# Performance work log

Hardware: AMD Instinct MI355X
Metric: run time of the kernel (lower is better)

## Reference

```python
import jax, jax.numpy as jnp
from jax import lax
import numpy as np

D_MODEL = 1024
BATCH = 8
SEQ = 8192
DEPTH = 2

GRID_W = 64
CTX_LEN = 256
N_BRANCH = 3
GLA_HEADS = 4
GLA_DK = 64
GLA_DV = 128
GLA_GATE_RANK = 16
GLA_GATE_NORM = 16.0
GLA_CHUNK = 64
MLA_HEADS = 8
MLA_Q_LORA = 256
MLA_KV_LORA = 128
MLA_NOPE = 64
MLA_ROPE = 32
MLA_DV = 64
ROPE_THETA = 10000.0
ROPE_FREQS = MLA_ROPE // 4
Q_BLOCK = 128
SC_W = 512
D_FF = 2816
NORM_EPS = 1e-6
IN_SIZES = (GLA_HEADS * GLA_DK, GLA_HEADS * GLA_DK, GLA_HEADS * GLA_DV, GLA_HEADS * GLA_DV,
            2 * GLA_GATE_RANK, MLA_Q_LORA, MLA_KV_LORA, MLA_ROPE, SC_W, SC_W, SC_W,
            N_BRANCH * D_MODEL)
IN_W = sum(IN_SIZES)


def rms_norm(x, g):
    xf = x.astype(jnp.float32)
    y = xf * lax.rsqrt(jnp.mean(xf * xf, axis=-1, keepdims=True) + NORM_EPS)
    return (y * g).astype(x.dtype)


def modulate(h, shift, scale):
    return h * (1.0 + scale) + shift


def flip(t):
    return jnp.flip(t, axis=1)


def split_proj(p):
    idx = np.cumsum(IN_SIZES)[:-1].tolist()
    return jnp.split(p, idx, axis=-1)


def dwconv3(u, w):
    L = u.shape[1]
    up = jnp.pad(u, ((0, 0), (1, 1), (0, 0)))
    return up[:, 0:L] * w[0] + up[:, 1:L + 1] * w[1] + up[:, 2:L + 2] * w[2]


def axial_rope(rows):
    row = jnp.repeat(jnp.arange(rows, dtype=jnp.float32), GRID_W)
    col = jnp.tile(jnp.arange(GRID_W, dtype=jnp.float32), rows)
    inv = ROPE_THETA ** (-jnp.arange(ROPE_FREQS, dtype=jnp.float32) / ROPE_FREQS)
    ang = jnp.stack([row[:, None] * inv, col[:, None] * inv], axis=1)
    return jnp.cos(ang), jnp.sin(ang)


def apply_rope(x, cos, sin):
    xr = x.reshape(x.shape[:-1] + (2, 2, ROPE_FREQS)).astype(jnp.float32)
    x0, x1 = xr[..., 0, :], xr[..., 1, :]
    out = jnp.stack([x0 * cos - x1 * sin, x1 * cos + x0 * sin], axis=-2)
    return out.reshape(x.shape).astype(x.dtype)


def gla_heads(t, dh):
    return t.reshape(t.shape[0], t.shape[1], GLA_HEADS, dh)


def gla_log_decay(lr, w2, b2):
    z = (lr @ w2 + b2).astype(jnp.float32)
    return gla_heads(jax.nn.log_sigmoid(z) / GLA_GATE_NORM, GLA_DK)


def gla_chunked(q, k, v, log_a, s0):
    B, L, H, DK = q.shape
    DV = v.shape[-1]
    nc = L // GLA_CHUNK
    to_chunks = lambda t: t.reshape(B, nc, GLA_CHUNK, H, t.shape[-1])
    qc, kc, vc = to_chunks(q), to_chunks(k), to_chunks(v)
    b = jnp.cumsum(to_chunks(log_a).astype(jnp.float32), axis=2)
    b_last = b[:, :, -1:]
    q_in = qc * jnp.exp(b)
    k_in = kc * jnp.exp(-b)
    k_st = kc * jnp.exp(b_last - b)
    lower = jnp.tril(jnp.ones((GLA_CHUNK, GLA_CHUNK), dtype=bool))
    a_intra = jnp.where(lower, jnp.einsum('bnihd,bnjhd->bnhij', q_in, k_in), 0.0)
    o_intra = jnp.einsum('bnhij,bnjhv->bnihv', a_intra, vc)
    u = jnp.einsum('bnjhd,bnjhv->bnhdv', k_st, vc)
    decay = jnp.exp(b_last[:, :, 0])

    def step(s, xs):
        q_n, d_n, u_n = xs
        o_n = jnp.einsum('bihd,bhdv->bihv', q_n, s)
        return d_n[..., None] * s + u_n, o_n

    s_fin, o_inter = lax.scan(step, s0.astype(jnp.float32),
                              (q_in.swapaxes(0, 1), decay.swapaxes(0, 1), u.swapaxes(0, 1)))
    o = o_intra + o_inter.swapaxes(0, 1)
    return o.reshape(B, L, H, DV).astype(v.dtype), s_fin


def gla_final_state(k, v, log_a):
    b = jnp.cumsum(log_a.astype(jnp.float32), axis=1)
    return jnp.einsum('blhd,blhv->bhdv', k * jnp.exp(b[:, -1:] - b), v)


def gla_branch(q_a, k_a, v_a, r_a, alr, lp, s_f0, s_b0):
    B, L = q_a.shape[:2]
    q = gla_heads(q_a, GLA_DK) * GLA_DK ** -0.5
    k = gla_heads(k_a, GLA_DK)
    v = gla_heads(v_a, GLA_DV)
    lr_f, lr_b = jnp.split(alr, 2, axis=-1)
    la_f = gla_log_decay(lr_f, lp['w_gk2'][0], lp['b_gk2'][0])
    la_b = gla_log_decay(lr_b, lp['w_gk2'][1], lp['b_gk2'][1])
    o_f, _ = gla_chunked(q, k, v, la_f, s_f0)
    o_b, _ = gla_chunked(flip(q), flip(k), flip(v), flip(la_b), s_b0)
    o = rms_norm(o_f + flip(o_b), lp['gla_norm_g'].reshape(GLA_HEADS, GLA_DV))
    return (o.reshape(B, L, GLA_HEADS * GLA_DV) * jax.nn.silu(r_a)) @ lp['w_br_a']


def mla_q(cq, lp, rope):
    B, L = cq.shape[:2]
    q = (rms_norm(cq, lp['mla_q_norm_g']) @ lp['w_uq']).reshape(B, L, MLA_HEADS, MLA_NOPE + MLA_ROPE)
    if rope is not None:
        q_rope = apply_rope(q[..., MLA_NOPE:], rope[0][:, None], rope[1][:, None])
        q = jnp.concatenate([q[..., :MLA_NOPE], q_rope], axis=-1)
    return q * (MLA_NOPE + MLA_ROPE) ** -0.5


def mla_kv(ckv, kr, lp, rope):
    B, L = ckv.shape[:2]
    kv = (rms_norm(ckv, lp['mla_kv_norm_g']) @ lp['w_ukv']).reshape(B, L, MLA_HEADS, MLA_NOPE + MLA_DV)
    k_nope, v = kv[..., :MLA_NOPE], kv[..., MLA_NOPE:]
    if rope is not None:
        kr = apply_rope(kr, rope[0], rope[1])
    k_rope = jnp.broadcast_to(kr[:, :, None, :], (B, L, MLA_HEADS, MLA_ROPE))
    return jnp.concatenate([k_nope, k_rope], axis=-1), v


def softmax_attend(q, k, v):
    s = jnp.einsum('bqhd,bkhd->bhqk', q, k).astype(jnp.float32)
    p = jax.nn.softmax(s, axis=-1).astype(v.dtype)
    return jnp.einsum('bhqk,bkhv->bqhv', p, v)


def blocked_attend(q, k, v):
    B, L, H, Dq = q.shape
    qb = q.reshape(B, L // Q_BLOCK, Q_BLOCK, H, Dq).swapaxes(0, 1)
    o = lax.map(lambda qq: softmax_attend(qq, k, v), qb)
    return o.swapaxes(0, 1).reshape(B, L, H, v.shape[-1])


def short_conv_branch(sb, sc, sx, lp):
    return (sb * dwconv3(sc * sx, lp['sc_w'])) @ lp['w_br_c']


def merge_branches(y_a, y_b, y_c, gates, lp):
    g_a, g_b, g_c = jnp.split(jax.nn.sigmoid(gates), N_BRANCH, axis=-1)
    return (g_a * y_a + g_b * y_b + g_c * y_c) @ lp['w_o']


def context_memory(proj_c, lp):
    _, k_a, v_a, _, alr, _, ckv, kr, _, _, _, _ = split_proj(proj_c)
    k = gla_heads(k_a, GLA_DK)
    v = gla_heads(v_a, GLA_DV)
    lr_f, lr_b = jnp.split(alr, 2, axis=-1)
    s_f = gla_final_state(k, v, gla_log_decay(lr_f, lp['w_gk2'][0], lp['b_gk2'][0]))
    s_b = gla_final_state(flip(k), flip(v), flip(gla_log_decay(lr_b, lp['w_gk2'][1], lp['b_gk2'][1])))
    k_m, v_m = mla_kv(ckv, kr, lp, None)
    return (k_m, v_m, s_f, s_b)


def latent_mixers(proj, lp, rope, mem):
    k_ctx, v_ctx, s_f, s_b = mem
    q_a, k_a, v_a, r_a, alr, cq, ckv, kr, sb, sc, sx, gates = split_proj(proj)
    y_a = gla_branch(q_a, k_a, v_a, r_a, alr, lp, s_f, s_b)
    q = mla_q(cq, lp, rope)
    k, v = mla_kv(ckv, kr, lp, rope)
    o = blocked_attend(q, jnp.concatenate([k, k_ctx], axis=1), jnp.concatenate([v, v_ctx], axis=1))
    y_b = o.reshape(o.shape[0], o.shape[1], MLA_HEADS * MLA_DV) @ lp['w_br_b']
    y_c = short_conv_branch(sb, sc, sx, lp)
    return merge_branches(y_a, y_b, y_c, gates, lp)


def context_mixers(proj_c, lp, mem):
    k_ctx, v_ctx, _, _ = mem
    q_a, k_a, v_a, r_a, alr, cq, _, _, sb, sc, sx, gates = split_proj(proj_c)
    zero = jnp.zeros((proj_c.shape[0], GLA_HEADS, GLA_DK, GLA_DV), jnp.float32)
    y_a = gla_branch(q_a, k_a, v_a, r_a, alr, lp, zero, zero)
    o = softmax_attend(mla_q(cq, lp, None), k_ctx, v_ctx)
    y_b = o.reshape(o.shape[0], o.shape[1], MLA_HEADS * MLA_DV) @ lp['w_br_b']
    y_c = short_conv_branch(sb, sc, sx, lp)
    return merge_branches(y_a, y_b, y_c, gates, lp)


def conv_ffn(h, lp):
    g = dwconv3(h @ lp['w_ffn_gate'], lp['ffn_conv_w']) + lp['ffn_conv_b']
    return (jax.nn.silu(g) * (h @ lp['w_ffn_up'])) @ lp['w_ffn_down']


def setup_inputs(seed: int = 0) -> dict:
    key = jax.random.key(seed)
    ks = iter(jax.random.split(key, 32))

    def nrm(shape, scale):
        return jax.random.normal(next(ks), shape, jnp.float32) * scale

    def gain(shape):
        return 1.0 + nrm(shape, 0.05)

    L = DEPTH
    D = D_MODEL
    return {
        'x': nrm((BATCH, SEQ, D), 1.0),
        'c': nrm((BATCH, D), 1.0),
        'ctx': nrm((BATCH, CTX_LEN, D), 1.0),
        'c_ctx': nrm((D,), 1.0),
        'w_ada': nrm((L, D, 6 * D), 0.5 * D ** -0.5),
        'b_ada': nrm((L, 6 * D), 0.02),
        'norm1_g': gain((L, D)),
        'w_in': nrm((L, D, IN_W), D ** -0.5),
        'w_gk2': nrm((L, 2, GLA_GATE_RANK, GLA_HEADS * GLA_DK), GLA_GATE_RANK ** -0.5),
        'b_gk2': nrm((L, 2, GLA_HEADS * GLA_DK), 0.1),
        'gla_norm_g': gain((L, GLA_HEADS * GLA_DV)),
        'mla_q_norm_g': gain((L, MLA_Q_LORA)),
        'w_uq': nrm((L, MLA_Q_LORA, MLA_HEADS * (MLA_NOPE + MLA_ROPE)), MLA_Q_LORA ** -0.5),
        'mla_kv_norm_g': gain((L, MLA_KV_LORA)),
        'w_ukv': nrm((L, MLA_KV_LORA, MLA_HEADS * (MLA_NOPE + MLA_DV)), MLA_KV_LORA ** -0.5),
        'sc_w': nrm((L, 3, SC_W), 3 ** -0.5),
        'w_br_a': nrm((L, GLA_HEADS * GLA_DV, D), (GLA_HEADS * GLA_DV) ** -0.5),
        'w_br_b': nrm((L, MLA_HEADS * MLA_DV, D), (MLA_HEADS * MLA_DV) ** -0.5),
        'w_br_c': nrm((L, SC_W, D), SC_W ** -0.5),
        'w_o': nrm((L, D, D), D ** -0.5),
        'norm2_g': gain((L, D)),
        'w_ffn_gate': nrm((L, D, D_FF), D ** -0.5),
        'w_ffn_up': nrm((L, D, D_FF), D ** -0.5),
        'ffn_conv_w': nrm((L, 3, D_FF), 3 ** -0.5),
        'ffn_conv_b': nrm((L, D_FF), 0.02),
        'w_ffn_down': nrm((L, D_FF, D), D_FF ** -0.5),
        'final_norm_g': gain((D,)),
    }


def reference(x, c, ctx, c_ctx, w_ada, b_ada, norm1_g, w_in, w_gk2, b_gk2, gla_norm_g,
              mla_q_norm_g, w_uq, mla_kv_norm_g, w_ukv, sc_w, w_br_a, w_br_b, w_br_c, w_o,
              norm2_g, w_ffn_gate, w_ffn_up, ffn_conv_w, ffn_conv_b, w_ffn_down, final_norm_g):
    rows = x.shape[1] // GRID_W
    rope = axial_rope(rows)
    xc = ctx
    for l in range(DEPTH):
        last = l == DEPTH - 1
        lp = {
            'w_gk2': w_gk2[l], 'b_gk2': b_gk2[l], 'gla_norm_g': gla_norm_g[l],
            'mla_q_norm_g': mla_q_norm_g[l], 'w_uq': w_uq[l],
            'mla_kv_norm_g': mla_kv_norm_g[l], 'w_ukv': w_ukv[l], 'sc_w': sc_w[l],
            'w_br_a': w_br_a[l], 'w_br_b': w_br_b[l], 'w_br_c': w_br_c[l], 'w_o': w_o[l],
            'w_ffn_gate': w_ffn_gate[l], 'w_ffn_up': w_ffn_up[l], 'ffn_conv_w': ffn_conv_w[l],
            'ffn_conv_b': ffn_conv_b[l], 'w_ffn_down': w_ffn_down[l],
        }
        mod = jax.nn.silu(c) @ w_ada[l] + b_ada[l]
        mod_c = jax.nn.silu(c_ctx) @ w_ada[l] + b_ada[l]
        sh1, sc1, g1, sh2, sc2, g2 = jnp.split(mod[:, None, :], 6, axis=-1)
# ... rest of the reference not shown
```

## Files before the change

### kernel.hip

```cpp
#include <hip/hip_runtime.h>
#include <hip/hip_cooperative_groups.h>
#include <cstdio>
#include <cstdint>
namespace cg = cooperative_groups;

typedef unsigned short u16;
typedef __attribute__((ext_vector_type(8))) short bf16x8;
typedef __attribute__((ext_vector_type(4))) float f32x4;
typedef __attribute__((ext_vector_type(16))) float f32x16;

#ifndef SINGLE_LAUNCH
#define SINGLE_LAUNCH 1
#endif

constexpr int DM = 1024, SEQ = 8192, CTXL = 256, NBATCH = 8, INW = 6592, INWP = 6656, DFF = 2816;
constexpr int C_QA = 0, C_KA = 256, C_VA = 512, C_RA = 1024, C_ALR = 1536, C_CQ = 1568, C_CKV = 1824,
              C_KR = 1952, C_SB = 1984, C_SC = 2496, C_SX = 3008, C_GATE = 3520;
constexpr int NKEY = SEQ + CTXL;
constexpr int NCHUNK = NKEY / 64;
constexpr float EPS = 1e-6f;
constexpr int LDS_BYTES = 65536 + 256;
constexpr int SLOT_OFF = 65536;
constexpr int NPH_PER = 11;
constexpr int NBG = 4;
// ... 80 lines not shown
__device__ __forceinline__ void st_nt(void* p, float4 v) { f32x4 t = {v.x, v.y, v.z, v.w}; __builtin_nontemporal_store(t, (f32x4*)p); }
__device__ __forceinline__ float silu_f(float x) { return x / (1.f + __expf(-x)); }
__device__ __forceinline__ float sigmoid_f(float x) { return 1.f / (1.f + __expf(-x)); }

__device__ __forceinline__ void rowinfo(int r, int NB, int& bl, int& pos, int& isctx) {
  const int nl = NB * SEQ;
  if (r < nl) { bl = r >> 13; pos = r & (SEQ - 1); isctx = 0; }
  else { const int rc = r - nl; bl = rc >> 8; pos = rc & (CTXL - 1); isctx = 1; }
}
__device__ __forceinline__ int chunk_row(int bl, int cidx, int NB) {
  return cidx < 128 ? bl * SEQ + cidx * 64 : NB * SEQ + bl * CTXL + (cidx - 128) * 64;
}

template <class CntF, class BodyF>
__device__ __forceinline__ void run_q8(int* ctr8, CntF cntf, BodyF body) {
  volatile int* slot = (volatile int*)(smem + SLOT_OFF);
  int q = blockIdx.x & 7, tries = 0, item;
  __syncthreads();
  if (threadIdx.x == 0) {
    int v = atomicAdd(&ctr8[q], 1);
    while (v >= cntf(q) && tries < 8) { q = (q + 1) & 7; ++tries; if (tries < 8) v = atomicAdd(&ctr8[q], 1); }
    slot[0] = (tries < 8) ? v : -1; slot[1] = q; slot[2] = tries;
  }
  __syncthreads();
  item = slot[0]; q = slot[1]; tries = slot[2];
  while (item >= 0) {
    int nxt = 0;
    if (threadIdx.x == 0) nxt = atomicAdd(&ctr8[q], 1);
    body(q, item);
    __syncthreads();
    if (threadIdx.x == 0) {
      int qq = q, t = tries;
      while (nxt >= cntf(qq) && t < 8) { qq = (qq + 1) & 7; ++t; if (t < 8) nxt = atomicAdd(&ctr8[qq], 1); }
      slot[0] = (t < 8) ? nxt : -1; slot[1] = qq; slot[2] = t;
    }
    __syncthreads();
    item = slot[0]; q = slot[1]; tries = slot[2];
  }
}
#define QA_CNT(N) [=](int q_) { return ((N) - q_ + 7) >> 3; }
#define QA_ID(q_, j_) ((j_) * 8 + (q_))

__device__ __forceinline__ int opaque_tid() {
  int t = threadIdx.x;
  asm volatile("" : "+v"(t));
  return t;
}
#define TIDX opaque_tid()
template <int M>
__device__ __forceinline__ float xor_lane(float v) {
  if constexpr (M == 32) {
    const unsigned u = __float_as_uint(v);
    const auto sw = __builtin_amdgcn_permlane32_swap(u, u, false, false);
    const int lane = __builtin_amdgcn_mbcnt_hi(~0u, __builtin_amdgcn_mbcnt_lo(~0u, 0u));
    return __uint_as_float(lane < 32 ? sw[1] : sw[0]);
  } else {
    return __uint_as_float((unsigned)__builtin_amdgcn_ds_swizzle((int)__float_as_uint(v), 0x1f | (M << 10)));
  }
}
__device__ __forceinline__ float wave_sum(float v) {
  v += xor_lane<32>(v); v += xor_lane<16>(v); v += xor_lane<8>(v);
  v += xor_lane<4>(v); v += xor_lane<2>(v); v += xor_lane<1>(v);
  return v;
}

__device__ __forceinline__ int lds_byte(int r, int c) {
  const int st = (r >> 4) * 2 + (c >> 5), rr = r & 15, cc = c & 31, ob = rr * 64 + cc * 2;
  return st * 1024 + (ob ^ (((ob >> 9) & 1) << 5));
}
__device__ __forceinline__ void stage_rc(int b, int& R, int& C) {
  const int st = b >> 10, sb = b & 1023, swz = sb ^ (((sb >> 9) & 1) << 5);
  R = (st >> 1) * 16 + (swz >> 6); C = (st & 1) * 32 + ((swz & 63) >> 1);
}

__device__ __forceinline__ void glds16(const void* g, void* l) {
  __builtin_amdgcn_global_load_lds((const __attribute__((address_space(1))) unsigned*)g,
                                   (__attribute__((address_space(3))) unsigned*)l, 16, 0, 0);
}

template <int NWI>
__device__ __forceinline__ void gemm_core(const u16* __restrict__ X, int ldx, const u16* __restrict__ W, int ldw,
                                          int K, f32x4 (&acc)[NWI][4]) {
  const int tid = TIDX, lane = tid & 63, wid = tid >> 6;
  const int wr = wid >> 1, wc = wid & 1, fr = lane & 15, fq = lane >> 4;
#pragma unroll
  for (int a = 0; a < NWI; ++a)
#pragma unroll
    for (int b = 0; b < 4; ++b) acc[a][b] = f32x4{0.f, 0.f, 0.f, 0.f};
  const int srow = tid >> 3, schunk = (tid & 7) ^ ((tid >> 4) & 7);
  const u16* xg = X + (size_t)srow * ldx + schunk * 8;
  const u16* wg = W + (size_t)srow * ldw + schunk * 8;
  const int xs = 32 * ldx, ws_ = 32 * ldw;
  const int g = fr >> 1;
  const int lo0 = fr * 128 + ((fq ^ g) << 4), lo1 = fr * 128 + (((fq ^ g) ^ 4) << 4);
  const char* xb = smem + wr * 8192;
  const char* wb = smem + 16384 + wc * (NWI * 2048);
  char* sdst = smem + tid * 16;
  const int nt = K >> 6;
  __syncthreads();
#pragma unroll
  for (int i = 0; i < 4; ++i) {
    glds16(xg + i * xs, sdst + i * 4096);
    if (i < NWI) glds16(wg + i * ws_, sdst + 16384 + i * 4096);
  }
  for (int kt = 0; kt < nt; ++kt) {
    asm volatile("s_waitcnt vmcnt(0)" ::: "memory");
    __syncthreads();
    const int cb = (kt & 1) * 32768;
// ... 76 lines not shown
  const int b = g * NBG + bl;
  if (from_input) return isctx ? p.in[2] + ((size_t)b * CTXL + pos) * DM : p.in[0] + ((size_t)b * SEQ + pos) * DM;
  return isctx ? p.xc + ((size_t)b * CTXL + pos) * DM : p.out + ((size_t)b * SEQ + pos) * DM;
}
__device__ __forceinline__ int mod_index(const Params& p, int g, int r) {
  int bl, pos, isctx; rowinfo(r, NBG, bl, pos, isctx);
  return isctx ? 8 : g * NBG + bl;
}

__device__ void conv_tile4(const float* __restrict__ src, int K, int N, u16* __restrict__ dst,
                           const float* __restrict__ scale, int ktile, int ngrp) {
  float* tile = (float*)smem;
  const int tid = TIDX;
  const int k0 = ktile * 64;
  const int kk = tid >> 4, n4 = (tid & 15) * 4;
  float4 v[4][4];
  float sc[4];
#pragma unroll
  for (int i = 0; i < 4; ++i) sc[i] = scale ? scale[k0 + kk + 16 * i] : 1.f;
#pragma unroll
  for (int t = 0; t < 4; ++t) {
    const int n0 = (ngrp * 4 + t) * 64;
#pragma unroll
    for (int i = 0; i < 4; ++i) {
      v[t][i] = make_float4(0.f, 0.f, 0.f, 0.f);
      if (n0 < N) v[t][i] = *(const float4*)(src + (size_t)(k0 + kk + 16 * i) * N + n0 + n4);
    }
  }
  const int nn = tid >> 3, k8 = (tid & 7) * 8;
#pragma unroll
  for (int t = 0; t < 4; ++t) {
    const int n0 = (ngrp * 4 + t) * 64;
    __syncthreads();
#pragma unroll
    for (int i = 0; i < 4; ++i) {
      const int k = kk + 16 * i;
      tile[k * 65 + n4 + 0] = v[t][i].x * sc[i]; tile[k * 65 + n4 + 1] = v[t][i].y * sc[i];
      tile[k * 65 + n4 + 2] = v[t][i].z * sc[i]; tile[k * 65 + n4 + 3] = v[t][i].w * sc[i];
    }
    __syncthreads();
#pragma unroll
    for (int i = 0; i < 2; ++i) {
      const int n = nn + 32 * i;
      uint4 o;
      o.x = pack2(tile[(k8 + 0) * 65 + n], tile[(k8 + 1) * 65 + n]);
      o.y = pack2(tile[(k8 + 2) * 65 + n], tile[(k8 + 3) * 65 + n]);
      o.z = pack2(tile[(k8 + 4) * 65 + n], tile[(k8 + 5) * 65 + n]);
      o.w = pack2(tile[(k8 + 6) * 65 + n], tile[(k8 + 7) * 65 + n]);
      *(uint4*)(dst + (size_t)(n0 + n) * K + k0 + k8) = o;
    }
  }
}

__device__ void sincos_d(double a, double& s, double& c) {
  const double k = rint(a * 0.6366197723675814);
  double r = fma(-k, 1.5707963267948966, a);
  r = fma(-k, 6.123233995736766e-17, r);
  const int q = ((int)k) & 3;
  const double r2 = r * r;
  const double sp = r * (1.0 + r2 * (-1.0 / 6 + r2 * (1.0 / 120 + r2 * (-1.0 / 5040 + r2 * (1.0 / 362880 + r2 * (-1.0 / 39916800 + r2 * (1.0 / 6227020800.0)))))));
  const double cp = 1.0 + r2 * (-0.5 + r2 * (1.0 / 24 + r2 * (-1.0 / 720 + r2 * (1.0 / 40320 + r2 * (-1.0 / 3628800 + r2 * (1.0 / 479001600.0 + r2 * (-1.0 / 87178291200.0)))))));
  s = (q == 0) ? sp : (q == 1) ? cp : (q == 2) ? -sp : -cp;
  c = (q == 0) ? cp : (q == 1) ? -sp : (q == 2) ? -cp : sp;
}

constexpr int CV_WIN = 0, CV_UQ = 416, CV_UKV = 428, CV_BRA = 436, CV_BRB = 468, CV_BRC = 500,
              CV_WO = 532, CV_GATE = 596, CV_UP = 772, CV_DN = 948, CV_LAYER = 1124;
constexpr int P0_CONV = 2 * CV_LAYER, P0_ADA = 2 * 192, P0_TOTAL = P0_CONV + P0_ADA + 1;

__device__ __forceinline__ void conv_item(const Params& p, int ci) {
  const int l = ci / CV_LAYER, j = ci % CV_LAYER;
  u16* wl = p.wt + (size_t)l * W_LAYER;
  if (j < CV_UQ)       { const int jj = j - CV_WIN;  conv_tile4(p.in[7] + (size_t)l * 1024 * INW, 1024, INW, wl + W_IN, nullptr, jj / 26, jj % 26); }
  else if (j < CV_UKV) { const int jj = j - CV_UQ;   conv_tile4(p.in[12] + (size_t)l * 256 * 768, 256, 768, wl + W_UQ, p.in[11] + l * 256, jj / 3, jj % 3); }
  else if (j < CV_BRA) { const int jj = j - CV_UKV;  conv_tile4(p.in[14] + (size_t)l * 128 * 1024, 128, 1024, wl + W_UKV, p.in[13] + l * 128, jj / 4, jj % 4); }
  else if (j < CV_BRB) { const int jj = j - CV_BRA;  conv_tile4(p.in[16] + (size_t)l * 512 * 1024, 512, 1024, wl + W_BRA, nullptr, jj / 4, jj % 4); }
  else if (j < CV_BRC) { const int jj = j - CV_BRB;  conv_tile4(p.in[17] + (size_t)l * 512 * 1024, 512, 1024, wl + W_BRB, nullptr, jj / 4, jj % 4); }
  else if (j < CV_WO)  { const int jj = j - CV_BRC;  conv_tile4(p.in[18] + (size_t)l * 512 * 1024, 512, 1024, wl + W_BRC, nullptr, jj / 4, jj % 4); }
  else if (j < CV_GATE){ const int jj = j - CV_WO;   conv_tile4(p.in[19] + (size_t)l * 1024 * 1024, 1024, 1024, wl + W_O, nullptr, jj / 4, jj % 4); }
  else if (j < CV_UP)  { const int jj = j - CV_GATE; conv_tile4(p.in[21] + (size_t)l * 1024 * DFF, 1024, DFF, wl + W_GU, nullptr, jj / 11, jj % 11); }
  else if (j < CV_DN)  { const int jj = j - CV_UP;   conv_tile4(p.in[22] + (size_t)l * 1024 * DFF, 1024, DFF, wl + W_GU + (size_t)DFF * 1024, nullptr, jj / 11, jj % 11); }
  else                 { const int jj = j - CV_DN;   conv_tile4(p.in[25] + (size_t)l * DFF * 1024, DFF, 1024, wl + W_DN, nullptr, jj / 4, jj % 4); }
}
constexpr int P0_EARLY = CV_UQ;
constexpr int P0_DEFER = P0_CONV - P0_EARLY;

__device__ void phase0(const Params& p, int* ctr) {
  run_q8(ctr, QA_CNT(P0_ADA + 1 + P0_EARLY), [&](int q_, int j_) {
    const int it = QA_ID(q_, j_);
    const int tid = TIDX;
    if (it >= P0_ADA + 1) {
      conv_item(p, it - (P0_ADA + 1));
    } else if (it < P0_ADA) {
      const int a = it, l = a / 192, cg_ = a % 192;
      float* sc = (float*)smem;
      float* red = sc + 9 * 1024;
      for (int e = tid; e < 9 * 1024; e += 256) {
        const int v = e >> 10, k = e & 1023;
        const float cv = (v < 8) ? p.in[1][v * 1024 + k] : p.in[3][k];
        sc[e] = cv / (1.f + expf(-cv));
      }
      __syncthreads();
      const int kg = tid >> 5, cn = tid & 31;
      const float* wa = p.in[4] + (size_t)l * 1024 * 6144 + cg_ * 32 + cn;
      float a0 = 0, a1 = 0, a2 = 0, a3 = 0, a4 = 0, a5 = 0, a6 = 0, a7 = 0, a8 = 0;
#pragma unroll 8
      for (int i = 0; i < 128; ++i) {
        const int k = kg + 8 * i;
        const float w = wa[(size_t)k * 6144];
        a0 += sc[k] * w; a1 += sc[1024 + k] * w; a2 += sc[2048 + k] * w; a3 += sc[3072 + k] * w;
        a4 += sc[4096 + k] * w; a5 += sc[5120 + k] * w; a6 += sc[6144 + k] * w; a7 += sc[7168 + k] * w;
        a8 += sc[8192 + k] * w;
      }
      float* rr = red + kg * 288 + cn;
      rr[0] = a0; rr[32] = a1; rr[64] = a2; rr[96] = a3; rr[128] = a4; rr[160] = a5; rr[192] = a6; rr[224] = a7; rr[256] = a8;
      __syncthreads();
      for (int e = tid; e < 288; e += 256) {
        float s = 0.f;
#pragma unroll
        for (int g8 = 0; g8 < 8; ++g8) s += red[g8 * 288 + e];
        const int v = e >> 5, n = cg_ * 32 + (e & 31);
        p.mod[((size_t)l * 9 + v) * 6144 + n] = s + p.in[5][l * 6144 + n];
      }
    } else {
      for (int e = tid; e < 1024; e += 256) {
        const int pos = e >> 3, f = e & 7;
        const float inv = (f == 0) ? 1.0f : (f == 1) ? 0.31622776601683794f : (f == 2) ? 0.1f : (f == 3) ? 0.031622776601683794f
                        : (f == 4) ? 0.01f : (f == 5) ? 0.0031622776601683794f : (f == 6) ? 0.001f : 0.00031622776601683794f;
        const float ang = (float)pos * inv;
        double s, c; sincos_d((double)ang, s, c);
        p.rope[e * 2] = (float)c; p.rope[e * 2 + 1] = (float)s;
      }
    }
  });
}

__device__ void phase_norm(const Params& p, int l, int g, int which, int* ctr) {
  const int nitems = (which == 1 && l == 1) ? NBG * SEQ / 16 : RG / 16;
  const float* gam = (which == 0 ? p.in[6] : p.in[20]) + l * DM;
  const int shoff = which == 0 ? 0 : 3072, scoff = which == 0 ? 1024 : 4096;
  const int from_input = (which == 0 && l == 0);
  for (int it = blockIdx.x; it < nitems; it += gridDim.x) {
    const int lane = TIDX & 63, wid = TIDX >> 6;
    const int r0 = it * 16 + wid * 4;
    const float* xr = xsrc_row_ptr(p, g, r0, from_input);
    const float* mrow = p.mod + ((size_t)l * 9 + mod_index(p, g, r0)) * 6144;
    float4 v[4][4], gg[4], sh[4], sc[4];
#pragma unroll
    for (int rr = 0; rr < 4; ++rr)
#pragma unroll
      for (int i = 0; i < 4; ++i) v[rr][i] = *(const float4*)(xr + (size_t)rr * DM + lane * 4 + i * 256);
#pragma unroll
    for (int i = 0; i < 4; ++i) {
      const int c = lane * 4 + i * 256;
      gg[i] = *(const float4*)(gam + c); sh[i] = *(const float4*)(mrow + shoff + c); sc[i] = *(const float4*)(mrow + scoff + c);
    }
#pragma unroll
    for (int rr = 0; rr < 4; ++rr) {
      float ss = 0.f;
#pragma unroll
      for (int i = 0; i < 4; ++i)
        ss += v[rr][i].x * v[rr][i].x + v[rr][i].y * v[rr][i].y + v[rr][i].z * v[rr][i].z + v[rr][i].w * v[rr][i].w;
      ss = wave_sum(ss);
      const float rstd = rsqrtf(ss * (1.f / 1024.f) + EPS);
#pragma unroll
      for (int i = 0; i < 4; ++i) {
        const int c = lane * 4 + i * 256;
        uint2 o;
        o.x = pack2(v[rr][i].x * rstd * gg[i].x * (1.f + sc[i].x) + sh[i].x, v[rr][i].y * rstd * gg[i].y * (1.f + sc[i].y) + sh[i].y);
        o.y = pack2(v[rr][i].z * rstd * gg[i].z * (1.f + sc[i].z) + sh[i].z, v[rr][i].w * rstd * gg[i].w * (1.f + sc[i].w) + sh[i].w);
        st_nt(p.h + (size_t)(r0 + rr) * DM + c, o);
      }
    }
  }
}

__device__ void phase_proj(const Params& p, int l, int* ctr, bool first) {
  const int MT = RG / 128, NT = INWP / 128;
  const u16* W = p.wt + (size_t)l * W_LAYER + W_IN;
  const int ndef = first ? P0_DEFER : 0;
  run_q8(ctr, [=](int q_) { return ((ndef - q_ + 7) >> 3) + (mlo(q_ + 1, MT) - mlo(q_, MT)) * NT; }, [&](int q_, int jq_) {
    const int nd = (ndef - q_ + 7) >> 3;
    if (jq_ < nd) { conv_item(p, P0_EARLY + QA_ID(q_, jq_)); return; }
    const int j_ = jq_ - nd;
// ... 166 lines not shown
    else { kfp[i >> 1] = ksf; kbp[i >> 1] = ksb; }
  }
  *(uint4*)(kTf + dk * 72 + tg * 16) = make_uint4(kfp[0], kfp[1], kfp[2], kfp[3]);
  *(uint4*)(kTf + dk * 72 + tg * 16 + 8) = make_uint4(kfp[4], kfp[5], kfp[6], kfp[7]);
  *(uint4*)(kTb + dk * 72 + tg * 16) = make_uint4(kbp[0], kbp[1], kbp[2], kbp[3]);
  *(uint4*)(kTb + dk * 72 + tg * 16 + 8) = make_uint4(kbp[4], kbp[5], kbp[6], kbp[7]);
  const size_t cb = ((size_t)(bl * NCHUNK + cidx) * 4 + h) * 2;
  if (tg == 0) {
    p.dec[(cb + 0) * 64 + dk] = __expf(bfl);
    p.dec[(cb + 1) * 64 + dk] = __expf(bb0);
  }
  __syncthreads();
  const int l31 = lane & 31, hh = lane >> 5;
  u16* U = p.h;
#pragma unroll
  for (int dir = 0; dir < 2; ++dir) {
    const u16* kT = dir ? kTb : kTf;
#pragma unroll
    for (int dkt = 0; dkt < 2; ++dkt) {
      f32x16 acc;
#pragma unroll
      for (int e = 0; e < 16; ++e) acc[e] = 0.f;
#pragma unroll
      for (int s = 0; s < 4; ++s) {
        const bf16x8 a = *(const bf16x8*)(vT + (32 * wid + l31) * 72 + 16 * s + 8 * hh);
        const bf16x8 b = *(const bf16x8*)(kT + (32 * dkt + l31) * 72 + 16 * s + 8 * hh);
        acc = __builtin_amdgcn_mfma_f32_32x32x16_bf16(a, b, acc, 0, 0, 0);
      }
      u16* up = U + (cb + dir) * 8192;
#pragma unroll
      for (int e = 0; e < 16; ++e) {
        const int dv = 32 * wid + (e & 3) + 8 * (e >> 2) + 4 * hh;
        up[dv * 64 + 32 * dkt + l31] = f2bf(acc[e]);
      }
    }
  }
}

__device__ void phase_postproj(const Params& p, int l, int* ctr) {
  const int n_prep = NBG * NCHUNK * 4, n_rows = RG / 16;
  run_q8(ctr, QA_CNT(n_prep + n_rows), [&](int q_, int j_) {
    const int it = QA_ID(q_, j_);
    if (it < n_prep) gla_prep(p, l, it);
    else postproj_rows(p, l, it - n_prep);
  });
}

__device__ void gla_scan(const Params& p, int it) {
  const int tid = TIDX;
  const int sl = it & 7, dir = (it >> 3) & 1, h = (it >> 4) & 3, bl = it >> 6;
  const int e0 = sl * 1024 + tid * 4;
  const int dk = e0 & 63;
  const u16* U = p.h;
  f32x4 S = {0.f, 0.f, 0.f, 0.f};
  for (int s0 = 0; s0 < NCHUNK; s0 += 12) {
    uint2 u4[12]; f32x4 d4[12];
#pragma unroll
    for (int j = 0; j < 12; ++j) {
      const int step = s0 + j;
      const int cidx = dir ? (NCHUNK - 1 - step) : (step < 4 ? 128 + step : step - 4);
      const size_t base = ((size_t)(bl * NCHUNK + cidx) * 4 + h) * 2 + dir;
      u4[j] = *(const uint2*)(U + base * 8192 + e0);
      d4[j] = *(const f32x4*)(p.dec + base * 64 + dk);
    }
#pragma unroll
    for (int j = 0; j < 12; ++j) {
      const int step = s0 + j;
      const int cidx = dir ? (NCHUNK - 1 - step) : (step < 4 ? 128 + step : step - 4);
      const size_t base = ((size_t)(bl * NCHUNK + cidx) * 4 + h) * 2 + dir;
      uint2 o; o.x = pack2(S[0], S[1]); o.y = pack2(S[2], S[3]);
      st_nt(p.ss + base * 8192 + e0, o);
      S = d4[j] * S + f32x4{bflo(u4[j].x), bfhi(u4[j].x), bflo(u4[j].y), bfhi(u4[j].y)};
    }
  }
}

__device__ void q_tile(const Params& p, int l, int t) {
  const int MT = RG / 128;
  const int nt = t / MT, mt = t % MT;
  f32x4 acc[4][4];
  gemm_core<4>(p.proj + (size_t)mt * 128 * INW + C_CQ, INW, p.wt + (size_t)l * W_LAYER + W_UQ + (size_t)nt * 128 * 256, 256, 256, acc);
  EPI_VARS
  const float QS = 0.10206207261596577f * 1.4426950408889634f;
  int bl, pos0, isctx; rowinfo(mt * 128, NBG, bl, pos0, isctx);
  float rsq[4];
  uint2 qo[4][4];
#pragma unroll
  for (int xi = 0; xi < 4; ++xi) rsq[xi] = p.rstdq[mt * 128 + EPI_TR(xi)] * QS;
#pragma unroll
  for (int xi = 0; xi < 4; ++xi) {
    const int tr = EPI_TR(xi), r = mt * 128 + tr, pos = pos0 + tr;
    const float rs = rsq[xi];
#pragma unroll
    for (int wi = 0; wi < 4; ++wi) {
      const int n16 = (nt * 128 + wc_ * 64 + wi * 16) >> 4;
      const int m6 = n16 % 6;
      float v0 = acc[wi][xi][0] * rs, v1 = acc[wi][xi][1] * rs, v2 = acc[wi][xi][2] * rs, v3 = acc[wi][xi][3] * rs;
      if (m6 >= 4 && !isctx) {
        const float p0 = xor_lane<32>(v0), p1 = xor_lane<32>(v1), p2 = xor_lane<32>(v2), p3 = xor_lane<32>(v3);
        const int pa = (m6 == 5) ? (pos & 63) : (pos >> 6);
        const int f0 = (fq_ & 1) * 4;
        const float* rp = p.rope + (pa * 8 + f0) * 2;
        const float4 cs01 = *(const float4*)rp, cs23 = *(const float4*)(rp + 4);
        const float sg = (fq_ >= 2) ? 1.f : -1.f;
        v0 = v0 * cs01.x + sg * p0 * cs01.y;
        v1 = v1 * cs01.z + sg * p1 * cs01.w;
        v2 = v2 * cs23.x + sg * p2 * cs23.y;
// ... 247 lines not shown
#pragma unroll
      for (int jt = 0; jt < 2; ++jt)
#pragma unroll
        for (int s2 = 0; s2 < 2; ++s2) {
          const bf16x8 pfr = pack8(aacc[jt], 8 * s2);
          const bf16x8 a = ld2x8(vT + dvrow * 72 + 32 * jt + 16 * s2 + 4 * hh);
          oacc[dt] = __builtin_amdgcn_mfma_f32_32x32x16_bf16(a, pfr, oacc[dt], 0, 0, 0);
        }
#pragma unroll
      for (int s = 0; s < 4; ++s) {
        oacc[dt] = __builtin_amdgcn_mfma_f32_32x32x16_bf16(sfr[dir][dt][s], qfr[s], oacc[dt], 0, 0, 0);
      }
    }
  }
  float ss = 0.f;
#pragma unroll
  for (int e = 0; e < 16; ++e) ss += oacc[0][e] * oacc[0][e] + oacc[1][e] * oacc[1][e];
  ss += xor_lane<32>(ss);
  if (hh == 0) part[wid * 32 + l31] = ss;
  __syncthreads();
  const float totss = part[wid * 32 + l31] + part[(wid ^ 2) * 32 + l31];
  const float rstd = rsqrtf(totss * (1.f / 128.f) + EPS);
  const int r = r0 + 32 * itl + l31;
  const float* gam = p.in[10] + l * 512 + h * 128;
  u16* aa = p.h;
#pragma unroll
  for (int dt = 0; dt < 2; ++dt)
#pragma unroll
    for (int gq_ = 0; gq_ < 4; ++gq_) {
      const int dv0 = 64 * dvh + 32 * dt + 8 * gq_ + 4 * hh;
      const uint2 ra = *(const uint2*)(p.proj + (size_t)r * INW + C_RA + h * 128 + dv0);
      const float4 g4 = *(const float4*)(gam + dv0);
      uint2 o;
      o.x = pack2(oacc[dt][4 * gq_ + 0] * rstd * g4.x * silu_f(bflo(ra.x)), oacc[dt][4 * gq_ + 1] * rstd * g4.y * silu_f(bfhi(ra.x)));
      o.y = pack2(oacc[dt][4 * gq_ + 2] * rstd * g4.z * silu_f(bflo(ra.y)), oacc[dt][4 * gq_ + 3] * rstd * g4.w * silu_f(bfhi(ra.y)));
      *(uint2*)(aa + (size_t)r * 512 + h * 128 + dv0) = o;
    }
}

__device__ void phase_attn(const Params& p, int l, int* ctr) {
  const int nqb = (l == 1) ? 64 : 66, nck = (l == 1) ? 128 : NCHUNK;
  const int per_q = NBG * nqb;
  const int n_gla = NBG * nck * 4;
  run_q8(ctr, [=](int q_) { return per_q + ((n_gla - q_ + 7) >> 3); }, [&](int q_, int j_) {
    if (j_ < per_q) attn_item(p, ((j_ / nqb) * 8 + q_) * 66 + (j_ % nqb));
    else {
      const int gi = QA_ID(q_, j_ - per_q);
      gla_out(p, l, (gi / (nck * 4)) * (NCHUNK * 4) + gi % (nck * 4));
    }
  });
}

__device__ void phase_merge(const Params& p, int l, int* ctr) {
  const int MT = (l == 1 ? NBG * SEQ / 128 : RG / 128), NT = 16;
  const u16* wl = p.wt + (size_t)l * W_LAYER;
  run_q8(ctr, GEMM_CNT(MT, NT), [&](int q_, int j_) {
    int mt, nt; tile_order(j_, mlo(q_ + 1, MT) - mlo(q_, MT), NT, mt, nt); mt += mlo(q_, MT);
    const int tid = TIDX, lane = tid & 63, wid = tid >> 6;
    const int wr = wid >> 1, wc = wid & 1, fr = lane & 15, fq = lane >> 4;
    f32x4 macc[2][4], acc[2][4];
#pragma unroll
    for (int a = 0; a < 2; ++a)
#pragma unroll
      for (int b = 0; b < 4; ++b) { macc[a][b] = f32x4{0.f, 0.f, 0.f, 0.f}; acc[a][b] = f32x4{0.f, 0.f, 0.f, 0.f}; }
    const int srow = tid >> 3, schunk = (tid & 7) ^ ((tid >> 4) & 7);
    const size_t xo = (size_t)(mt * 128 + srow) * 512 + schunk * 8;
    const size_t wo = (size_t)(nt * 64 + srow) * 512 + schunk * 8;
    const u16* xg0 = p.h + xo;
    const u16* xg1 = p.h + (size_t)RG * 512 + xo;
    const u16* xg2 = p.uc + xo;
    const u16* wg0 = wl + W_BRA + wo;
    const u16* wg1 = wl + W_BRB + wo;
    const u16* wg2 = wl + W_BRC + wo;
    const int g = fr >> 1;
    const int lo0 = fr * 128 + ((fq ^ g) << 4), lo1 = fr * 128 + (((fq ^ g) ^ 4) << 4);
    const char* xb = smem + wr * 8192;
    const char* wb = smem + 16384 + wc * 4096;
    char* sdst = smem + tid * 16;
    const u16* gbase = p.proj + (size_t)(mt * 128 + wr * 64 + fr) * INW + C_GATE + nt * 64 + wc * 32 + fq * 4;
    uint2 gts[2][4];
#pragma unroll
    for (int wi = 0; wi < 2; ++wi)
#pragma unroll
      for (int xi = 0; xi < 4; ++xi) gts[wi][xi] = *(const uint2*)(gbase + (size_t)xi * 16 * INW + wi * 16);
    __syncthreads();
#pragma unroll
    for (int i = 0; i < 4; ++i) {
      glds16(xg0 + i * (32 * 512), sdst + i * 4096);
      if (i < 2) glds16(wg0 + i * (32 * 512), sdst + 16384 + i * 4096);
    }
    for (int kt = 0; kt < 24; ++kt) {
      asm volatile("s_waitcnt vmcnt(0)" ::: "memory");
      __syncthreads();
      const int cb = (kt & 1) * 32768;
      if (kt + 1 < 24) {
        const int nbr = (kt + 1) >> 3, ko = ((kt + 1) & 7) * 64, nb = 32768 - cb;
        const u16* xg = (nbr == 0 ? xg0 : nbr == 1 ? xg1 : xg2) + ko;
        const u16* wg = (nbr == 0 ? wg0 : nbr == 1 ? wg1 : wg2) + ko;
#pragma unroll
        for (int i = 0; i < 4; ++i) {
          glds16(xg + i * (32 * 512), sdst + nb + i * 4096);
          if (i < 2) glds16(wg + i * (32 * 512), sdst + nb + 16384 + i * 4096);
        }
      }
      bf16x8 wf[2][2], xf[2][4];
#pragma unroll
      for (int i = 0; i < 2; ++i) {
        wf[0][i] = *(const bf16x8*)(wb + cb + i * 2048 + lo0);
        wf[1][i] = *(const bf16x8*)(wb + cb + i * 2048 + lo1);
      }
#pragma unroll
      for (int i = 0; i < 4; ++i) {
        xf[0][i] = *(const bf16x8*)(xb + cb + i * 2048 + lo0);
        xf[1][i] = *(const bf16x8*)(xb + cb + i * 2048 + lo1);
      }
      __builtin_amdgcn_sched_barrier(0);
#pragma unroll
      for (int k = 0; k < 2; ++k)
#pragma unroll
        for (int wi = 0; wi < 2; ++wi)
#pragma unroll
          for (int xi = 0; xi < 4; ++xi)
            acc[wi][xi] = __builtin_amdgcn_mfma_f32_16x16x32_bf16(wf[k][wi], xf[k][xi], acc[wi][xi], 0, 0, 0);
      __builtin_amdgcn_sched_barrier(0);
      if ((kt & 7) == 7) {
        const int br = kt >> 3;
#pragma unroll
        for (int wi = 0; wi < 2; ++wi)
#pragma unroll
          for (int xi = 0; xi < 4; ++xi) {
            const uint2 gt = gts[wi][xi];
            macc[wi][xi][0] += sigmoid_f(bflo(gt.x)) * acc[wi][xi][0];
            macc[wi][xi][1] += sigmoid_f(bfhi(gt.x)) * acc[wi][xi][1];
            macc[wi][xi][2] += sigmoid_f(bflo(gt.y)) * acc[wi][xi][2];
            macc[wi][xi][3] += sigmoid_f(bfhi(gt.y)) * acc[wi][xi][3];
            acc[wi][xi] = f32x4{0.f, 0.f, 0.f, 0.f};
            if (br < 2) gts[wi][xi] = *(const uint2*)(gbase + (size_t)xi * 16 * INW + wi * 16 + (br + 1) * 1024);
          }
      }
    }
    uint2 o[2][4];
#pragma unroll
    for (int wi = 0; wi < 2; ++wi)
#pragma unroll
      for (int xi = 0; xi < 4; ++xi) {
        o[wi][xi].x = pack2(macc[wi][xi][0], macc[wi][xi][1]); o[wi][xi].y = pack2(macc[wi][xi][2], macc[wi][xi][3]);
      }
    store_tile_bf16<2>(o, p.m + (size_t)(mt * 128 + wr * 64) * DM + nt * 64 + wc * 32, DM);
  });
}

__device__ void phase_resid(const Params& p, int l, int g, int which, int* ctr) {
  const int MT = (l == 1 ? NBG * SEQ / 128 : RG / 128), NT = 8;
  const u16* wl = p.wt + (size_t)l * W_LAYER;
  const u16* X = which == 0 ? p.m : p.proj + (size_t)RG * DFF;
  const int ldx = which == 0 ? DM : DFF, K = which == 0 ? DM : DFF;
  const u16* W = wl + (which == 0 ? W_O : W_DN);
  const int goff = which == 0 ? 2048 : 5120;
  const int from_input = (which == 0 && l == 0);
  run_q8(ctr, GEMM_CNT(MT, NT), [&](int q_, int j_) {
    int mt, nt; tile_order(j_, mlo(q_ + 1, MT) - mlo(q_, MT), NT, mt, nt); mt += mlo(q_, MT);
    f32x4 acc[4][4];
    gemm_core<4>(X + (size_t)mt * 128 * ldx, ldx, W + (size_t)nt * 128 * K, K, K, acc);
    EPI_VARS
    const float* mrow = p.mod + ((size_t)l * 9 + mod_index(p, g, mt * 128)) * 6144 + goff + nt * 128 + wc_ * 64;
    __syncthreads();
    char* lb = smem + wid_ * 16384;
#pragma unroll
    for (int wi = 0; wi < 4; ++wi)
#pragma unroll
      for (int xi = 0; xi < 4; ++xi) {
        const int r = xi * 16 + fr_, c = wi * 4 + fq_;
        *(f32x4*)(lb + r * 256 + ((c ^ (r & 15)) << 4)) = acc[wi][xi];
      }
    const int c16 = lane_ & 15, rsub = lane_ >> 4;
    const float* xs = xsrc_row_ptr(p, g, mt * 128 + wr_ * 64, from_input) + nt * 128 + wc_ * 64 + c16 * 4;
    float* xd = xrow_ptr(p, g, mt * 128 + wr_ * 64) + nt * 128 + wc_ * 64 + c16 * 4;
    const float4 gv = *(const float4*)(mrow + c16 * 4);
#pragma unroll
    for (int half = 0; half < 2; ++half) {
      float4 xv[8];
#pragma unroll
      for (int it = 0; it < 8; ++it) xv[it] = *(const float4*)(xs + (size_t)((half * 8 + it) * 4 + rsub) * DM);
#pragma unroll
      for (int it = 0; it < 8; ++it) {
        const int row = (half * 8 + it) * 4 + rsub;
        const f32x4 a = *(const f32x4*)(lb + row * 256 + ((c16 ^ (row & 15)) << 4));
        float4 o;
        o.x = xv[it].x + gv.x * a[0]; o.y = xv[it].y + gv.y * a[1]; o.z = xv[it].z + gv.z * a[2]; o.w = xv[it].w + gv.w * a[3];
        *(float4*)(xd + (size_t)row * DM) = o;
      }
    }
  });
}

__device__ void phase_gate(const Params& p, int l, int* ctr) {
  const int MT = (l == 1 ? NBG * SEQ / 128 : RG / 128), NT = 22;
  const u16* W = p.wt + (size_t)l * W_LAYER + W_GU;
  run_q8(ctr, GEMM_CNT(MT, NT), [&](int q_, int j_) {
    int mt, nt; tile_order(j_, mlo(q_ + 1, MT) - mlo(q_, MT), NT, mt, nt); mt += mlo(q_, MT);
    f32x4 acc[4][4];
// ... 273 lines not shown
```

Baseline: 13.27 ms.

## Widen merge GEMM N-tile to 128, use float sincos, simplify lane swap

```diff
diff --git a/kernel.hip b/kernel.hip
--- a/kernel.hip
+++ b/kernel.hip
@@ -156,8 +156,7 @@
   if constexpr (M == 32) {
     const unsigned u = __float_as_uint(v);
     const auto sw = __builtin_amdgcn_permlane32_swap(u, u, false, false);
-    const int lane = __builtin_amdgcn_mbcnt_hi(~0u, __builtin_amdgcn_mbcnt_lo(~0u, 0u));
-    return __uint_as_float(lane < 32 ? sw[1] : sw[0]);
+    return __uint_as_float(sw[0] ^ sw[1] ^ u);
   } else {
     return __uint_as_float((unsigned)__builtin_amdgcn_ds_swizzle((int)__float_as_uint(v), 0x1f | (M << 10)));
   }
@@ -340,14 +339,14 @@
   }
 }
 
-__device__ void sincos_d(double a, double& s, double& c) {
-  const double k = rint(a * 0.6366197723675814);
-  double r = fma(-k, 1.5707963267948966, a);
-  r = fma(-k, 6.123233995736766e-17, r);
+__device__ __forceinline__ void sincos_f(float a, float& s, float& c) {
+  const float k = rintf(a * 0.63661977236758134f);
+  float r = fmaf(-k, 1.5707963705062866f, a);
+  r = fmaf(-k, -4.371138828673793e-08f, r);
   const int q = ((int)k) & 3;
-  const double r2 = r * r;
-  const double sp = r * (1.0 + r2 * (-1.0 / 6 + r2 * (1.0 / 120 + r2 * (-1.0 / 5040 + r2 * (1.0 / 362880 + r2 * (-1.0 / 39916800 + r2 * (1.0 / 6227020800.0)))))));
-  const double cp = 1.0 + r2 * (-0.5 + r2 * (1.0 / 24 + r2 * (-1.0 / 720 + r2 * (1.0 / 40320 + r2 * (-1.0 / 3628800 + r2 * (1.0 / 479001600.0 + r2 * (-1.0 / 87178291200.0)))))));
+  const float r2 = r * r;
+  const float sp = r * (1.0f + r2 * (-1.6666667e-1f + r2 * (8.3333333e-3f + r2 * (-1.9841270e-4f + r2 * 2.7557319e-6f))));
+  const float cp = 1.0f + r2 * (-0.5f + r2 * (4.1666667e-2f + r2 * (-1.3888889e-3f + r2 * (2.4801587e-5f + r2 * -2.7557319e-7f))));
   s = (q == 0) ? sp : (q == 1) ? cp : (q == 2) ? -sp : -cp;
   c = (q == 0) ? cp : (q == 1) ? -sp : (q == 2) ? -cp : sp;
 }
@@ -416,8 +415,8 @@
         const float inv = (f == 0) ? 1.0f : (f == 1) ? 0.31622776601683794f : (f == 2) ? 0.1f : (f == 3) ? 0.031622776601683794f
                         : (f == 4) ? 0.01f : (f == 5) ? 0.0031622776601683794f : (f == 6) ? 0.001f : 0.00031622776601683794f;
         const float ang = (float)pos * inv;
-        double s, c; sincos_d((double)ang, s, c);
-        p.rope[e * 2] = (float)c; p.rope[e * 2 + 1] = (float)s;
+        float s, c; sincos_f(ang, s, c);
+        p.rope[e * 2] = c; p.rope[e * 2 + 1] = s;
       }
     }
   });
@@ -690,7 +689,9 @@
   const int e0 = sl * 1024 + tid * 4;
   const int dk = e0 & 63;
   const u16* U = p.h;
-  f32x4 S = {0.f, 0.f, 0.f, 0.f};
+  float z0 = 0.f;
+  asm volatile("" : "+v"(z0));
+  f32x4 S = {z0, z0, z0, z0};
   for (int s0 = 0; s0 < NCHUNK; s0 += 12) {
     uint2 u4[12]; f32x4 d4[12];
 #pragma unroll
@@ -1044,20 +1045,20 @@
 }
 
 __device__ void phase_merge(const Params& p, int l, int* ctr) {
-  const int MT = (l == 1 ? NBG * SEQ / 128 : RG / 128), NT = 16;
+  const int MT = (l == 1 ? NBG * SEQ / 128 : RG / 128), NT = 8;
   const u16* wl = p.wt + (size_t)l * W_LAYER;
   run_q8(ctr, GEMM_CNT(MT, NT), [&](int q_, int j_) {
     int mt, nt; tile_order(j_, mlo(q_ + 1, MT) - mlo(q_, MT), NT, mt, nt); mt += mlo(q_, MT);
     const int tid = TIDX, lane = tid & 63, wid = tid >> 6;
     const int wr = wid >> 1, wc = wid & 1, fr = lane & 15, fq = lane >> 4;
-    f32x4 macc[2][4], acc[2][4];
-#pragma unroll
-    for (int a = 0; a < 2; ++a)
+    f32x4 macc[4][4], acc[4][4];
+#pragma unroll
+    for (int a = 0; a < 4; ++a)
 #pragma unroll
       for (int b = 0; b < 4; ++b) { macc[a][b] = f32x4{0.f, 0.f, 0.f, 0.f}; acc[a][b] = f32x4{0.f, 0.f, 0.f, 0.f}; }
     const int srow = tid >> 3, schunk = (tid & 7) ^ ((tid >> 4) & 7);
     const size_t xo = (size_t)(mt * 128 + srow) * 512 + schunk * 8;
-    const size_t wo = (size_t)(nt * 64 + srow) * 512 + schunk * 8;
+    const size_t wo = (size_t)(nt * 128 + srow) * 512 + schunk * 8;
     const u16* xg0 = p.h + xo;
     const u16* xg1 = p.h + (size_t)RG * 512 + xo;
     const u16* xg2 = p.uc + xo;
@@ -1067,19 +1068,14 @@
     const int g = fr >> 1;
     const int lo0 = fr * 128 + ((fq ^ g) << 4), lo1 = fr * 128 + (((fq ^ g) ^ 4) << 4);
     const char* xb = smem + wr * 8192;
-    const char* wb = smem + 16384 + wc * 4096;
+    const char* wb = smem + 16384 + wc * 8192;
     char* sdst = smem + tid * 16;
-    const u16* gbase = p.proj + (size_t)(mt * 128 + wr * 64 + fr) * INW + C_GATE + nt * 64 + wc * 32 + fq * 4;
-    uint2 gts[2][4];
-#pragma unroll
-    for (int wi = 0; wi < 2; ++wi)
-#pragma unroll
-      for (int xi = 0; xi < 4; ++xi) gts[wi][xi] = *(const uint2*)(gbase + (size_t)xi * 16 * INW + wi * 16);
+    const u16* gbase = p.proj + (size_t)(mt * 128 + wr * 64 + fr) * INW + C_GATE + nt * 128 + wc * 64 + fq * 4;
     __syncthreads();
 #pragma unroll
     for (int i = 0; i < 4; ++i) {
       glds16(xg0 + i * (32 * 512), sdst + i * 4096);
-      if (i < 2) glds16(wg0 + i * (32 * 512), sdst + 16384 + i * 4096);
+      glds16(wg0 + i * (32 * 512), sdst + 16384 + i * 4096);
     }
     for (int kt = 0; kt < 24; ++kt) {
       asm volatile("s_waitcnt vmcnt(0)" ::: "memory");
@@ -1092,33 +1088,35 @@
 #pragma unroll
         for (int i = 0; i < 4; ++i) {
           glds16(xg + i * (32 * 512), sdst + nb + i * 4096);
-          if (i < 2) glds16(wg + i * (32 * 512), sdst + nb + 16384 + i * 4096);
+          glds16(wg + i * (32 * 512), sdst + nb + 16384 + i * 4096);
         }
       }
-      bf16x8 wf[2][2], xf[2][4];
-#pragma unroll
-      for (int i = 0; i < 2; ++i) {
-        wf[0][i] = *(const bf16x8*)(wb + cb + i * 2048 + lo0);
-        wf[1][i] = *(const bf16x8*)(wb + cb + i * 2048 + lo1);
-      }
-#pragma unroll
-      for (int i = 0; i < 4; ++i) {
-        xf[0][i] = *(const bf16x8*)(xb + cb + i * 2048 + lo0);
-        xf[1][i] = *(const bf16x8*)(xb + cb + i * 2048 + lo1);
-      }
-      __builtin_amdgcn_sched_barrier(0);
-#pragma unroll
-      for (int k = 0; k < 2; ++k)
-#pragma unroll
-        for (int wi = 0; wi < 2; ++wi)
+      const bool last = (kt & 7) == 7;
+      const int br = kt >> 3;
+      uint2 gts[4][4];
+      if (last) {
+#pragma unroll
+        for (int wi = 0; wi < 4; ++wi)
+#pragma unroll
+          for (int xi = 0; xi < 4; ++xi) gts[wi][xi] = *(const uint2*)(gbase + (size_t)xi * 16 * INW + wi * 16 + br * 1024);
+      }
+#pragma unroll
+      for (int k = 0; k < 2; ++k) {
+        const int lo = k ? lo1 : lo0;
+        bf16x8 wf[4], xf[4];
+#pragma unroll
+        for (int i = 0; i < 4; ++i) wf[i] = *(const bf16x8*)(wb + cb + i * 2048 + lo);
+#pragma unroll
+        for (int i = 0; i < 4; ++i) xf[i] = *(const bf16x8*)(xb + cb + i * 2048 + lo);
+#pragma unroll
+        for (int wi = 0; wi < 4; ++wi)
 #pragma unroll
           for (int xi = 0; xi < 4; ++xi)
-            acc[wi][xi] = __builtin_amdgcn_mfma_f32_16x16x32_bf16(wf[k][wi], xf[k][xi], acc[wi][xi], 0, 0, 0);
-      __builtin_amdgcn_sched_barrier(0);
-      if ((kt & 7) == 7) {
-        const int br = kt >> 3;
-#pragma unroll
-        for (int wi = 0; wi < 2; ++wi)
+            acc[wi][xi] = __builtin_amdgcn_mfma_f32_16x16x32_bf16(wf[wi], xf[xi], acc[wi][xi], 0, 0, 0);
+      }
+      if (last) {
+#pragma unroll
+        for (int wi = 0; wi < 4; ++wi)
 #pragma unroll
           for (int xi = 0; xi < 4; ++xi) {
             const uint2 gt = gts[wi][xi];
@@ -1127,18 +1125,17 @@
             macc[wi][xi][2] += sigmoid_f(bflo(gt.y)) * acc[wi][xi][2];
             macc[wi][xi][3] += sigmoid_f(bfhi(gt.y)) * acc[wi][xi][3];
             acc[wi][xi] = f32x4{0.f, 0.f, 0.f, 0.f};
-            if (br < 2) gts[wi][xi] = *(const uint2*)(gbase + (size_t)xi * 16 * INW + wi * 16 + (br + 1) * 1024);
           }
       }
     }
-    uint2 o[2][4];
-#pragma unroll
-    for (int wi = 0; wi < 2; ++wi)
+    uint2 o[4][4];
+#pragma unroll
+    for (int wi = 0; wi < 4; ++wi)
 #pragma unroll
       for (int xi = 0; xi < 4; ++xi) {
         o[wi][xi].x = pack2(macc[wi][xi][0], macc[wi][xi][1]); o[wi][xi].y = pack2(macc[wi][xi][2], macc[wi][xi][3]);
       }
-    store_tile_bf16<2>(o, p.m + (size_t)(mt * 128 + wr * 64) * DM + nt * 64 + wc * 32, DM);
+    store_tile_bf16<4>(o, p.m + (size_t)(mt * 128 + wr * 64) * DM + nt * 128 + wc * 64, DM);
   });
 }
 
```

Measured after the change: 13.05 ms. No clear change (-1.7%).
